# Kernel optimization log

Measured on AMD Instinct MI355X. Metric: run time of the kernel, lower is better.

The kernel has to match this reference:

```python
"""One layer of a hybrid bidirectional encoder trunk applied to two request batches
with the same parameter arrays.

Layer (pre-norm, plain residuals):
  xn = RMSNorm(x)
  [q|k|v|u|Bg|Cg|gate_logits] = xn @ w_in                (one combined projection)
  a  = 2-D neighbourhood attention(q, k, v) over the token grid (8 heads x 64)
  c  = Bg * conv3_depthwise(Cg * u)                        (short gated conv, 512 ch)
  g_a, g_c = sigmoid(gate_logits + b_gate)                 (per-channel, D_MODEL wide)
  x  = x + (g_a * (a @ w_attn_branch) + g_c * (c @ w_conv_branch)) @ w_out
  x  = x + SwiGLU(RMSNorm(x))
y = RMSNorm_final(x)

Inputs : x_prompt (BATCH, SEQ, D_MODEL), x_sample (DEC_BATCH, DEC_SEQ, D_MODEL), weights.
Outputs: (y_prompt (BATCH, SEQ, D_MODEL), y_sample (DEC_BATCH, DEC_SEQ, D_MODEL)).
"""
import jax, jax.numpy as jnp
from jax import lax
import numpy as np

D_MODEL = 1024
BATCH = 8
SEQ = 8192
DEPTH = 1
DEC_BATCH = 2
DEC_SEQ = 8192

GRID_W = 64
N_HEADS = 8
HEAD_DIM = 64
D_ATTN = N_HEADS * HEAD_DIM
D_CONV = 512
CONV_W = 3
WIN_ROWS_MAX = 8
WIN_COLS = 16
COL_BLOCK = 16
KEY_COL_BLOCK = COL_BLOCK + WIN_COLS
N_COL_BLOCKS = GRID_W // COL_BLOCK
N_BRANCHES = 2
D_IN_PROJ = 3 * D_ATTN + 3 * D_CONV + N_BRANCHES * D_MODEL
D_FF = ((8 * D_MODEL + 3 * 256 - 1) // (3 * 256)) * 256
RMS_EPS = 1e-6
NEG_INF = -1e30


def rms_norm(x, g):
    xf = x.astype(jnp.float32)
    y = xf * lax.rsqrt(jnp.mean(xf * xf, axis=-1, keepdims=True) + RMS_EPS)
    return (y * g.astype(jnp.float32)).astype(x.dtype)


def neighbourhood_attention(q, k, v, rpb):
    """q, k, v: (B, L, D_ATTN); rpb: (N_HEADS, 2*WIN_ROWS_MAX-1, 2*WIN_COLS-1).
    Each query attends to the clamped min(8, ROWS) x 16 window of grid neighbours.
    Keys/values are gathered per query grid row: the row band via dynamic_slice,
    then a 32-column key block per 16-column query block, masked to the exact window."""
    bsz, seq_len, _ = q.shape
    rows = seq_len // GRID_W
    wr = min(WIN_ROWS_MAX, rows)
    qg = q.reshape(bsz, rows, N_COL_BLOCKS, COL_BLOCK, N_HEADS, HEAD_DIM)
    kg = k.reshape(bsz, rows, GRID_W, N_HEADS, HEAD_DIM)
    vg = v.reshape(bsz, rows, GRID_W, N_HEADS, HEAD_DIM)

    j = np.arange(N_COL_BLOCKS)
    kcol = np.clip(j * COL_BLOCK - WIN_COLS // 2, 0, GRID_W - KEY_COL_BLOCK)[:, None] + np.arange(KEY_COL_BLOCK)[None, :]
    qcol = j[:, None] * COL_BLOCK + np.arange(COL_BLOCK)[None, :]
    cstart = np.clip(qcol - WIN_COLS // 2, 0, GRID_W - WIN_COLS)
    valid = (kcol[:, None, :] >= cstart[:, :, None]) & (kcol[:, None, :] < cstart[:, :, None] + WIN_COLS)
    col_idx = np.clip(kcol[:, None, :] - qcol[:, :, None] + WIN_COLS - 1, 0, 2 * WIN_COLS - 2)
    valid = jnp.asarray(valid)
    rpb_cols = rpb[:, :, col_idx]
    scale = HEAD_DIM ** -0.5

    def row_step(r):
        rs = jnp.clip(r - wr // 2, 0, rows - wr)
        qb = lax.dynamic_index_in_dim(qg, r, axis=1, keepdims=False)
        kr = lax.dynamic_slice_in_dim(kg, rs, wr, axis=1)
        vr = lax.dynamic_slice_in_dim(vg, rs, wr, axis=1)
        kb = kr[:, :, kcol]
        vb = vr[:, :, kcol]
        s = jnp.einsum('bjqhd,bwjkhd->bhjqwk', qb, kb).astype(jnp.float32) * scale
        ri = rs + jnp.arange(wr) - r + (WIN_ROWS_MAX - 1)
        bias = jnp.take(rpb_cols, ri, axis=1).transpose(0, 2, 3, 1, 4)
        s = s + bias[None].astype(jnp.float32)
        s = jnp.where(valid[None, None, :, :, None, :], s, NEG_INF)
        sh = s.shape
        p = jax.nn.softmax(s.reshape(sh[:4] + (wr * KEY_COL_BLOCK,)), axis=-1).reshape(sh)
        return jnp.einsum('bhjqwk,bwjkhd->bjqhd', p.astype(v.dtype), vb)

    out = lax.map(row_step, jnp.arange(rows))
    return out.transpose(1, 0, 2, 3, 4, 5).reshape(bsz, seq_len, D_ATTN)


def short_conv(z, w):
    """Centred depthwise width-3 convolution over positions. z: (B, L, C), w: (3, C)."""
    zp = jnp.pad(z, ((0, 0), (1, 1), (0, 0)))
    return zp[:, :-2] * w[0] + zp[:, 1:-1] * w[1] + zp[:, 2:] * w[2]


def mixer(xn, w_in, b_gate, rpb, conv_w, w_attn_branch, w_conv_branch, w_out):
    proj = jnp.einsum('bld,de->ble', xn, w_in)
    splits = np.cumsum([D_ATTN, D_ATTN, D_ATTN, D_CONV, D_CONV, D_CONV])
    q, k, v, u, bg, cg, gl = jnp.split(proj, splits, axis=-1)
    a = neighbourhood_attention(q, k, v, rpb)
    c = bg * short_conv(cg * u, conv_w)
    gates = jax.nn.sigmoid(gl + b_gate)
    g_a, g_c = jnp.split(gates, 2, axis=-1)
    merged = g_a * jnp.einsum('ble,ed->bld', a, w_attn_branch) + g_c * jnp.einsum('ble,ed->bld', c, w_conv_branch)
    return jnp.einsum('bld,de->ble', merged, w_out)


def swiglu(xn, w_ffn_in, w_ffn_down):
    h = jnp.einsum('bld,df->blf', xn, w_ffn_in)
    gate, up = jnp.split(h, 2, axis=-1)
    return jnp.einsum('blf,fd->bld', jax.nn.silu(gate) * up, w_ffn_down)


def trunk(x, norm_mix_g, w_in, b_gate, rpb, conv_w, w_attn_branch, w_conv_branch, w_out,
          norm_ffn_g, w_ffn_in, w_ffn_down, norm_final_g):
    for i in range(DEPTH):
        x = x + mixer(rms_norm(x, norm_mix_g[i]), w_in[i], b_gate[i], rpb[i], conv_w[i],
                      w_attn_branch[i], w_conv_branch[i], w_out[i])
        x = x + swiglu(rms_norm(x, norm_ffn_g[i]), w_ffn_in[i], w_ffn_down[i])
    return rms_norm(x, norm_final_g)


def setup_inputs(seed: int = 0) -> dict:
    key = jax.random.key(seed)
    ks = jax.random.split(key, 16)
    f32 = jnp.float32
    n = lambda k, shape, s: jax.random.normal(k, shape, f32) * s
    return {
        "x_prompt": n(ks[0], (BATCH, SEQ, D_MODEL), 1.0),
        "x_sample": n(ks[1], (DEC_BATCH, DEC_SEQ, D_MODEL), 1.0),
        "norm_mix_g": 1.0 + n(ks[2], (DEPTH, D_MODEL), 0.02),
        "w_in": n(ks[3], (DEPTH, D_MODEL, D_IN_PROJ), D_MODEL ** -0.5),
        "b_gate": n(ks[4], (DEPTH, N_BRANCHES * D_MODEL), 0.02),
        "rpb": n(ks[5], (DEPTH, N_HEADS, 2 * WIN_ROWS_MAX - 1, 2 * WIN_COLS - 1), 0.5),
        "conv_w": n(ks[6], (DEPTH, CONV_W, D_CONV), CONV_W ** -0.5),
        "w_attn_branch": n(ks[7], (DEPTH, D_ATTN, D_MODEL), D_ATTN ** -0.5),
        "w_conv_branch": n(ks[8], (DEPTH, D_CONV, D_MODEL), D_CONV ** -0.5),
        "w_out": n(ks[9], (DEPTH, D_MODEL, D_MODEL), D_MODEL ** -0.5),
        "norm_ffn_g": 1.0 + n(ks[10], (DEPTH, D_MODEL), 0.02),
        "w_ffn_in": n(ks[11], (DEPTH, D_MODEL, 2 * D_FF), D_MODEL ** -0.5),
        "w_ffn_down": n(ks[12], (DEPTH, D_FF, D_MODEL), D_FF ** -0.5),
        "norm_final_g": 1.0 + n(ks[13], (D_MODEL,), 0.02),
    }


def reference(x_prompt, x_sample, norm_mix_g, w_in, b_gate, rpb, conv_w, w_attn_branch,
              w_conv_branch, w_out, norm_ffn_g, w_ffn_in, w_ffn_down, norm_final_g):
    y_prompt = trunk(x_prompt, norm_mix_g, w_in, b_gate, rpb, conv_w, w_attn_branch, w_conv_branch,
                     w_out, norm_ffn_g, w_ffn_in, w_ffn_down, norm_final_g)
    y_sample = trunk(x_sample, norm_mix_g, w_in, b_gate, rpb, conv_w, w_attn_branch, w_conv_branch,
                     w_out, norm_ffn_g, w_ffn_in, w_ffn_down, norm_final_g)
    return (y_prompt, y_sample)
```

## Files before the change

### kernel.hip

```cpp
#include <hip/hip_runtime.h>
#include <hip/hip_cooperative_groups.h>
#include <cstdio>
#include <cstdint>
namespace cg = cooperative_groups;

#define DI __device__ __forceinline__
#define LAS __attribute__((address_space(3)))
typedef unsigned short bf16_t;
typedef short bf16x8 __attribute__((ext_vector_type(8)));
typedef short s16x4 __attribute__((ext_vector_type(4)));
typedef float f32x4 __attribute__((ext_vector_type(4)));
typedef float f32x2 __attribute__((ext_vector_type(2)));
typedef unsigned u32x4 __attribute__((ext_vector_type(4)));
typedef unsigned u32x2 __attribute__((ext_vector_type(2)));
typedef __bf16 bf16x2n __attribute__((ext_vector_type(2)));

constexpr int M = 81920, MP = 65536, D = 1024, DA = 512, DFF = 2816, SEQ = 8192;
constexpr int NIN = 5120, NMAIN = 4608;
constexpr float RMS_EPS = 1e-6f, LOG2E = 1.4426950408889634f;
constexpr float QSCALE = 0.125f * LOG2E;
constexpr size_t MiB = 1u << 20;
constexpr size_t WS_WIN = 1 * MiB, WS_WA = 11 * MiB, WS_WC = 12 * MiB, WS_WOUT = 13 * MiB, WS_WFI = 15 * MiB, WS_WFD = 26 * MiB;
constexpr size_t WS_RSQ1 = 32 * MiB, WS_RSQ2 = 38 * MiB;
constexpr size_t WS_G = 44 * MiB, WS_Q = 364 * MiB, WS_K = 444 * MiB, WS_VT = 524 * MiB, WS_UBC = 604 * MiB, WS_XN = 844 * MiB;
constexpr size_t WS_AC = WS_XN, WS_MG = WS_Q, WS_X1B = WS_VT, WS_ACT = WS_G, WS_END = 1004 * MiB;
constexpr int LDS_BYTES = 147456, MISC_OFF = 143360;

DI unsigned pk2(float lo, float hi) { f32x2 v = {lo, hi}; return __builtin_bit_cast(unsigned, __builtin_convertvector(v, bf16x2n)); }
DI float bf_lo(unsigned w) { return __uint_as_float(w << 16); }
DI float bf_hi(unsigned w) { return __uint_as_float(w & 0xffff0000u); }
DI float fast_sigmoid(float v) { return __builtin_amdgcn_rcpf(1.0f + __builtin_amdgcn_exp2f(-v * LOG2E)); }

namespace pg8 {
constexpr int BM = 256, BK = 64, HALF = 128, HTB = HALF * BK * 2, STAGE_BYTES = 8 * HTB, NXCD = 8, WGM = 8;
DI int lds_byte(int r, int c) { const int st = (r >> 4) * 2 + (c >> 5), rr = r & 15, cc = c & 31, ob = rr * 64 + cc * 2; return st * 1024 + (ob ^ (((ob >> 9) & 1) << 5)); }
DI void stage_rc(int b, int& R, int& C) { const int st = b / 1024, sb = b % 1024, swz = sb ^ (((sb >> 9) & 1) << 5); R = (st >> 1) * 16 + swz / 64; C = (st & 1) * 32 + (swz % 64) / 2; }
DI int perm32(int rho) { const int n = rho >> 4, i = rho & 15; return 8 * (i >> 2) + 4 * n + (i & 3); }

struct Unit { int pm, pn, kind; };
struct Gemm { const bf16_t* A; const bf16_t* Bt; int M, N, K, lda; };

struct StaticOrder {
    int nM, nN, nwg, G, c;
    DI void init(int M_, int N_, int G_, int c_) { nM = M_ / BM; nN = N_ / BM; nwg = nM * nN; G = G_; c = c_; }
    DI bool next(int i, Unit& u) const {
        const long L = (long)i * G + c; if (L >= nwg) return false;
        int wgid = (int)L; { const int q = nwg / NXCD, r = nwg % NXCD, xcd = wgid % NXCD, off = wgid / NXCD; wgid = (xcd < r ? xcd * (q + 1) : r * (q + 1) + (xcd - r) * q) + off; }
        const int nig = WGM * nN, gid = wgid / nig, fm = gid * WGM, gsz = (nM - fm) < WGM ? (nM - fm) : WGM;
        u.pm = fm + ((wgid % nig) % gsz); u.pn = (wgid % nig) / gsz; u.kind = 0; return true;
    }
    DI const char* a_ptr(const Gemm& g, const Unit& u, size_t tstepA) const { return (const char*)g.A + (size_t)u.pm * tstepA; }
    DI const char* b_ptr(const Gemm& g, const Unit& u, size_t tstepB) const { return (const char*)g.Bt + (size_t)u.pn * tstepB; }
};
struct DualOrder {
    StaticOrder s0, s1; const bf16_t* A1; const bf16_t* Bt1;
    DI bool next(int i, Unit& u) const {
        const long L = (long)i * s0.G + s0.c;
        if (L < s0.nwg) return s0.next(i, u);
        const long L1 = L - s0.nwg; if (L1 >= s1.nwg) return false;
        StaticOrder t = s1; t.c = (int)(L1 % s1.G); const bool ok = t.next((int)(L1 / s1.G), u); u.kind = 1; return ok;
    }
    DI const char* a_ptr(const Gemm& g, const Unit& u, size_t tstepA) const { return (const char*)(u.kind ? A1 : g.A) + (size_t)u.pm * tstepA; }
    DI const char* b_ptr(const Gemm& g, const Unit& u, size_t tstepB) const { return (const char*)(u.kind ? Bt1 : g.Bt) + (size_t)u.pn * tstepB; }
};

template <class Epi, class Sched, bool ALIGN_EPI>
DI void gemm_phase(LAS unsigned char* lds, const Gemm g, const Sched& S, const Epi& E) {
    const int tid = threadIdx.x, wid = __builtin_amdgcn_readfirstlane(tid >> 6), lane = tid & 63, wr = wid >> 2, wc = wid & 3, fr = lane & 15, fq = lane >> 4;
    const int K = g.K, nt = K / BK, lda = g.lda;
    unsigned voffA[2], voffB[2];
#pragma unroll
    for (int i = 0; i < 2; ++i) { int R, C; stage_rc(tid * 16 + i * 8192, R, C); const int Rb = Epi::PERM ? ((R & ~31) + perm32(R & 31)) : R;
        voffA[i] = (unsigned)(R * lda + C) * 2u; voffB[i] = (unsigned)(Rb * K + C) * 2u; }
    const size_t kstep = (size_t)(BK * 2);
    const size_t hstepA = (size_t)HALF * lda * 2, hstepB = (size_t)HALF * K * 2;
    const size_t tstepA = 2 * hstepA, tstepB = 2 * hstepB;
    const unsigned ldsw = (unsigned)wid * 1024u;
    const int aoff = lds_byte(wr * 64 + fr, fq * 8), boff = lds_byte(wc * 32 + fr, fq * 8);
#define PG8_SA(b, h) (((b) * 2 + (h)) * HTB)
#define PG8_SB(b, h) ((4 + (b) * 2 + (h)) * HTB)
#define PG8_STAGE(bufoff, gbase, voff) do { _Pragma("unroll") for (int _i = 0; _i < 2; ++_i) \
        __builtin_amdgcn_global_load_lds((const unsigned*)((const char*)(gbase) + (voff)[_i]), (LAS unsigned*)(lds + (bufoff) + ldsw + _i * 8192), 16, 0, 0); } while (0)
#define PG8_LDA(dst, b, h) do { _Pragma("unroll") for (int m = 0; m < 4; ++m) _Pragma("unroll") for (int k = 0; k < 2; ++k) dst[m][k] = *(const LAS bf16x8*)(lds + PG8_SA(b, h) + aoff + m * 2048 + k * 1024); } while (0)
#define PG8_LDB(dst, b, h) do { _Pragma("unroll") for (int n = 0; n < 2; ++n) _Pragma("unroll") for (int k = 0; k < 2; ++k) dst[n][k] = *(const LAS bf16x8*)(lds + PG8_SB(b, h) + boff + n * 2048 + k * 1024); } while (0)
#define PG8_MMA(ai, bj, At, Bt) do { __builtin_amdgcn_s_setprio(1); _Pragma("unroll") for (int m = 0; m < 4; ++m) _Pragma("unroll") for (int n = 0; n < 2; ++n) _Pragma("unroll") for (int k = 0; k < 2; ++k) \
        acc[ai][bj][m][n] = __builtin_amdgcn_mfma_f32_16x16x32_bf16(Bt[n][k], At[m][k], acc[ai][bj][m][n], 0, 0, 0); __builtin_amdgcn_s_setprio(0); } while (0)
#define PG8_WAIT_V(n) asm volatile("s_waitcnt vmcnt(" #n ")" ::: "memory")
#define PG8_WAIT_L(n) asm volatile("s_waitcnt lgkmcnt(" #n ")" ::: "memory")
#define PG8_BAR __builtin_amdgcn_s_barrier()
#define PG8_SCHED __builtin_amdgcn_sched_barrier(0)
    Unit cur, nxt; int ui = 0;
    if (!S.next(0, cur)) return;
    f32x4 acc[2][2][4][2];
#pragma unroll
    for (int a = 0; a < 2; ++a)
#pragma unroll
        for (int b = 0; b < 2; ++b)
#pragma unroll
            for (int m = 0; m < 4; ++m)
#pragma unroll
                for (int n = 0; n < 2; ++n) acc[a][b][m][n] = (f32x4){0.f, 0.f, 0.f, 0.f};
    bf16x8 At[4][2], B0[2][2], B1[2][2];
    const char* cA = S.a_ptr(g, cur, tstepA); const char* cB = S.b_ptr(g, cur, tstepB);
    PG8_STAGE(PG8_SB(0, 0), cB, voffB); PG8_STAGE(PG8_SB(0, 1), cB + hstepB, voffB); PG8_STAGE(PG8_SA(0, 0), cA, voffA); PG8_STAGE(PG8_SA(0, 1), cA + hstepA, voffA);
    if (wr == 1) PG8_BAR;
    PG8_WAIT_V(2); PG8_BAR;
    PG8_STAGE(PG8_SB(1, 0), cB + kstep, voffB); PG8_STAGE(PG8_SA(1, 0), cA + kstep, voffA); PG8_STAGE(PG8_SB(1, 1), cB + hstepB + kstep, voffB);
    PG8_WAIT_V(6); PG8_BAR;
    for (;;) {
        const bool has_next = S.next(ui + 1, nxt);
        const char* nA = has_next ? S.a_ptr(g, nxt, tstepA) : cA; const char* nB = has_next ? S.b_ptr(g, nxt, tstepB) : cB;
        for (int t = 0; t < nt; t += 2) {
            const bool last = (t == nt - 2);
            const char* a1 = cA + (size_t)(t + 1) * kstep;
            const char* a2 = last ? nA : cA + (size_t)(t + 2) * kstep; const char* b2 = last ? nB : cB + (size_t)(t + 2) * kstep;
            const char* a3 = a2 + kstep; const char* b3 = b2 + kstep;
            if constexpr (Epi::MID) { if (t == (nt >> 1)) E.mid(acc, cur, wr, wc, fr, fq); }
            PG8_LDB(B0, 0, 0); PG8_LDB(B1, 0, 1); PG8_SCHED; PG8_LDA(At, 0, 0); PG8_STAGE(PG8_SA(1, 1), a1 + hstepA, voffA);
            PG8_WAIT_V(8); PG8_WAIT_L(0); PG8_BAR; PG8_MMA(0, 0, At, B0); PG8_MMA(0, 1, At, B1); PG8_BAR; PG8_SCHED;
            PG8_LDA(At, 0, 1); PG8_STAGE(PG8_SB(0, 0), b2, voffB); PG8_STAGE(PG8_SB(0, 1), b2 + hstepB, voffB); PG8_STAGE(PG8_SA(0, 0), a2, voffA);
            PG8_WAIT_V(8); PG8_WAIT_L(0); PG8_BAR; PG8_MMA(1, 0, At, B0); PG8_MMA(1, 1, At, B1); PG8_BAR; PG8_SCHED;
            PG8_LDB(B0, 1, 0); PG8_LDB(B1, 1, 1); PG8_SCHED; PG8_LDA(At, 1, 0); PG8_STAGE(PG8_SA(0, 1), a2 + hstepA, voffA);
            PG8_WAIT_V(8); PG8_WAIT_L(0); PG8_BAR; PG8_MMA(0, 0, At, B0); PG8_MMA(0, 1, At, B1); PG8_BAR; PG8_SCHED;
            PG8_LDA(At, 1, 1); PG8_STAGE(PG8_SB(1, 0), b3, voffB); PG8_STAGE(PG8_SB(1, 1), b3 + hstepB, voffB); PG8_STAGE(PG8_SA(1, 0), a3, voffA);
            PG8_WAIT_V(8); PG8_WAIT_L(0); PG8_BAR; PG8_MMA(1, 0, At, B0); PG8_MMA(1, 1, At, B1); PG8_BAR; PG8_SCHED;
        }
        if constexpr (ALIGN_EPI) { if (wr == 0) PG8_BAR; }
        E(acc, cur, wr, wc, fr, fq);
        if (!has_next) break;
#pragma unroll
        for (int a = 0; a < 2; ++a)
#pragma unroll
// ... 48 lines not shown
                        unsigned q0[4], q1[4];
#pragma unroll
                        for (int e = 0; e < 4; ++e) { q0[e] = (unsigned)fmaxf(fast_sigmoid(v0[e]) * 255.0f + 0.5f, 1.0f); q1[e] = (unsigned)fmaxf(fast_sigmoid(v1[e]) * 255.0f + 0.5f, 1.0f); }
                        u32x2 w; w.x = q0[0] | (q0[1] << 8) | (q0[2] << 16) | (q0[3] << 24); w.y = q1[0] | (q1[1] << 8) | (q1[2] << 16) | (q1[3] << 24);
                        *(u32x2*)((unsigned char*)G + (size_t)(row0 + ai * 128 + m * 16) * 2048 + gcol + cl + bj * 128) = w;
                    } else { v0 = v0 * sc; v1 = v1 * sc;
                        u32x4 w; w.x = pk2(v0[0], v0[1]); w.y = pk2(v0[2], v0[3]); w.z = pk2(v1[0], v1[1]); w.w = pk2(v1[2], v1[3]);
                        *(u32x4*)(rowp + bj * 128) = w; } } }
    }
};
struct EpiVT {
    static constexpr bool MID = false;
    static constexpr bool PERM = true;
    bf16_t* VT;
    DI void operator()(const f32x4 (&acc)[2][2][4][2], const Unit& u, int wr, int wc, int fr, int fq) const {
        const int ch0 = u.pm * 256 + wr * 64 + fr, tokl = u.pn * 256 + wc * 32 + 8 * fq;
#pragma unroll
        for (int ai = 0; ai < 2; ++ai)
#pragma unroll
            for (int m = 0; m < 4; ++m) { const int ch = ch0 + ai * 128 + m * 16, h = ch >> 6, d = ch & 63;
#pragma unroll
                for (int bj = 0; bj < 2; ++bj) { const int tok = tokl + bj * 128, b = tok >> 13, t = tok & 8191, row = t >> 6, col = t & 63;
                    const f32x4 v0 = acc[ai][bj][m][0], v1 = acc[ai][bj][m][1];
                    u32x4 w; w.x = pk2(v0[0], v0[1]); w.y = pk2(v0[2], v0[3]); w.z = pk2(v1[0], v1[1]); w.w = pk2(v1[2], v1[3]);
                    *(u32x4*)(VT + ((((size_t)(b * 8 + h) * 128 + row) * 64 + d) * 64 + col)) = w; } }
    }
};
struct EpiP1 {
    static constexpr bool PERM = true, MID = false;
    EpiProj ep; EpiVT ev;
    DI void operator()(const f32x4 (&acc)[2][2][4][2], const Unit& u, int wr, int wc, int fr, int fq) const { if (u.kind) ev(acc, u, wr, wc, fr, fq); else ep(acc, u, wr, wc, fr, fq); }
};
struct EpiMerge {
    static constexpr bool PERM = true, MID = true;
    bf16_t* MG; const unsigned char* G;
    DI void mid(f32x4 (&acc)[2][2][4][2], const Unit& u, int wr, int wc, int fr, int fq) const {
        int row0 = u.pm * 256 + wr * 64 + fr, c0 = u.pn * 256 + wc * 32 + 8 * fq;
        asm volatile("" : "+v"(row0), "+v"(c0));
#pragma unroll
        for (int ai = 0; ai < 2; ++ai) {
            u32x2 ga[4][2], gc[4][2];
#pragma unroll
            for (int m = 0; m < 4; ++m)
#pragma unroll
                for (int bj = 0; bj < 2; ++bj) { const unsigned char* gp = G + (size_t)(row0 + ai * 128 + m * 16) * 2048 + c0 + bj * 128;
                    ga[m][bj] = *(const u32x2*)gp; gc[m][bj] = *(const u32x2*)(gp + 1024); }
#pragma unroll
            for (int m = 0; m < 4; ++m)
#pragma unroll
                for (int bj = 0; bj < 2; ++bj) { const u32x2 a = ga[m][bj], c = gc[m][bj];
#pragma unroll
                    for (int e = 0; e < 4; ++e) {
                        acc[ai][bj][m][0][e] *= (float)((a.x >> (8 * e)) & 0xffu) * __builtin_amdgcn_rcpf((float)((c.x >> (8 * e)) & 0xffu));
                        acc[ai][bj][m][1][e] *= (float)((a.y >> (8 * e)) & 0xffu) * __builtin_amdgcn_rcpf((float)((c.y >> (8 * e)) & 0xffu)); } }
            asm volatile("" ::: "memory");
        }
    }
    DI void operator()(const f32x4 (&acc)[2][2][4][2], const Unit& u, int wr, int wc, int fr, int fq) const {
        const int row0 = u.pm * 256 + wr * 64 + fr, c0 = u.pn * 256 + wc * 32 + 8 * fq;
        constexpr float I255 = 1.0f / 255.0f;
        u32x2 gc[2][4][2];
#pragma unroll
        for (int ai = 0; ai < 2; ++ai)
#pragma unroll
            for (int m = 0; m < 4; ++m)
#pragma unroll
                for (int bj = 0; bj < 2; ++bj) gc[ai][m][bj] = *(const u32x2*)(G + (size_t)(row0 + ai * 128 + m * 16) * 2048 + 1024 + c0 + bj * 128);
#pragma unroll
        for (int ai = 0; ai < 2; ++ai)
#pragma unroll
            for (int m = 0; m < 4; ++m)
#pragma unroll
                for (int bj = 0; bj < 2; ++bj) { const u32x2 c = gc[ai][m][bj];
                    f32x4 v0 = acc[ai][bj][m][0], v1 = acc[ai][bj][m][1];
#pragma unroll
                    for (int e = 0; e < 4; ++e) { v0[e] *= (float)((c.x >> (8 * e)) & 0xffu) * I255; v1[e] *= (float)((c.y >> (8 * e)) & 0xffu) * I255; }
                    u32x4 w; w.x = pk2(v0[0], v0[1]); w.y = pk2(v0[2], v0[3]); w.z = pk2(v1[0], v1[1]); w.w = pk2(v1[2], v1[3]);
                    *(u32x4*)(MG + (size_t)(row0 + ai * 128 + m * 16) * 1024 + c0 + bj * 128) = w; }
    }
};
struct EpiResid {
    static constexpr bool MID = false;
    static constexpr bool PERM = false;
    const float* xp; const float* xs; bf16_t* XB; float* RSQ; int inplace;
    DI void operator()(const f32x4 (&acc)[2][2][4][2], const Unit& u, int wr, int wc, int fr, int fq) const {
        const int row0 = u.pm * 256 + wr * 64 + fr, c0 = u.pn * 256 + wc * 32 + 4 * fq;
#pragma unroll
        for (int ai = 0; ai < 2; ++ai) {
            f32x4 xv[4][2][2];
            if (inplace) {
#pragma unroll
                for (int m = 0; m < 4; ++m) { const bf16_t* bp = XB + (size_t)(row0 + ai * 128 + m * 16) * 1024 + c0;
#pragma unroll
                    for (int bj = 0; bj < 2; ++bj)
#pragma unroll
                        for (int n = 0; n < 2; ++n) { const u32x2 w = *(const u32x2*)(bp + bj * 128 + n * 16); xv[m][bj][n] = (f32x4){bf_lo(w.x), bf_hi(w.x), bf_lo(w.y), bf_hi(w.y)}; } }
            } else {
#pragma unroll
                for (int m = 0; m < 4; ++m) { const int row = row0 + ai * 128 + m * 16;
                    const float* bp = (row < MP ? xp + (size_t)row * 1024 : xs + (size_t)(row - MP) * 1024) + c0;
#pragma unroll
                    for (int bj = 0; bj < 2; ++bj)
#pragma unroll
                        for (int n = 0; n < 2; ++n) xv[m][bj][n] = *(const f32x4*)(bp + bj * 128 + n * 16); }
            }
#pragma unroll
            for (int m = 0; m < 4; ++m) { const int row = row0 + ai * 128 + m * 16;
                float ss = 0.f;
#pragma unroll
                for (int bj = 0; bj < 2; ++bj)
#pragma unroll
                    for (int n = 0; n < 2; ++n) { const int c = c0 + bj * 128 + n * 16;
                        const f32x4 o = xv[m][bj][n] + acc[ai][bj][m][n];
                        u32x2 w; w.x = pk2(o[0], o[1]); w.y = pk2(o[2], o[3]); *(u32x2*)(XB + (size_t)row * 1024 + c) = w;
                        ss += (o[0] * o[0] + o[1] * o[1]) + (o[2] * o[2] + o[3] * o[3]); }
                ss += __shfl_xor(ss, 16); ss += __shfl_xor(ss, 32);
                if (fq == 0) RSQ[(size_t)row * 16 + u.pn * 4 + wc] = ss; }
        }
    }
};
struct EpiFfnIn {
    static constexpr bool MID = false;
    static constexpr bool PERM = true;
    bf16_t* ACT; const float* RSQ;
    DI void operator()(const f32x4 (&acc)[2][2][4][2], const Unit& u, int wr, int wc, int fr, int fq) const {
        const int row0 = u.pm * 256 + wr * 64 + fr, c0 = u.pn * 128 + wc * 32 + 8 * fq;
        f32x4 pr[2][4];
#pragma unroll
        for (int ai = 0; ai < 2; ++ai)
#pragma unroll
            for (int m = 0; m < 4; ++m) pr[ai][m] = *(const f32x4*)(RSQ + (size_t)(row0 + ai * 128 + m * 16) * 16 + 4 * fq);
#pragma unroll
        for (int ai = 0; ai < 2; ++ai)
#pragma unroll
            for (int m = 0; m < 4; ++m) { const size_t row = (size_t)(row0 + ai * 128 + m * 16);
                const f32x4 q = pr[ai][m];
                float s = (q[0] + q[1]) + (q[2] + q[3]); s += __shfl_xor(s, 16); s += __shfl_xor(s, 32);
                const float rs = 1.0f / sqrtf(s * (1.0f / 1024.0f) + RMS_EPS);
                float o[8];
#pragma unroll
                for (int n = 0; n < 2; ++n)
#pragma unroll
                    for (int e = 0; e < 4; ++e) { const float gt = acc[ai][0][m][n][e] * rs, up = acc[ai][1][m][n][e] * rs; o[4 * n + e] = gt * fast_sigmoid(gt) * up; }
                u32x4 w; w.x = pk2(o[0], o[1]); w.y = pk2(o[2], o[3]); w.z = pk2(o[4], o[5]); w.w = pk2(o[6], o[7]);
                *(u32x4*)(ACT + row * DFF + c0) = w; }
    }
};

DI float wave_sum(float v) {
#pragma unroll
    for (int o = 1; o < 64; o <<= 1) v += __shfl_xor(v, o);
    return v;
}
DI void transpose_item(const float* W, int K, int N, int srccol0, const float* ks, bf16_t* WT, int dstrow0, int kb, LAS float* scr, int lane, int ldw = 0, int koff = 0) {
    if (ldw == 0) ldw = K;
    const int k0 = 64 * kb;
#pragma unroll 8
    for (int i = 0; i < 32; ++i) { const int kk = 2 * i + (lane >> 5); float v = W[(size_t)(k0 + kk) * N + srccol0 + (lane & 31)]; if (ks) v *= ks[k0 + kk]; scr[kk * 33 + (lane & 31)] = v; }
    asm volatile("s_waitcnt lgkmcnt(0)" ::: "memory");
    const int c = lane & 7;
#pragma unroll
    for (int j = 0; j < 4; ++j) { const int n = (lane >> 3) + 8 * j; const LAS float* s = scr + (8 * c) * 33 + n;
        u32x4 o; o.x = pk2(s[0 * 33], s[1 * 33]); o.y = pk2(s[2 * 33], s[3 * 33]); o.z = pk2(s[4 * 33], s[5 * 33]); o.w = pk2(s[6 * 33], s[7 * 33]);
        *(u32x4*)(WT + (size_t)(dstrow0 + n) * ldw + koff + k0 + 8 * c) = o; }
    asm volatile("s_waitcnt lgkmcnt(0)" ::: "memory");
}

struct Params { const float* in[14]; float* out; unsigned char* ws; int ph_lo, ph_hi; };

DI void p0_prologue(const Params& p, LAS unsigned char* lds, int gw, int NGW, int wave, int lane) {
    unsigned char* ws = p.ws;
    LAS float* scr = (LAS float*)(lds + wave * 16384);
    const float *w_in = p.in[3], *wa = p.in[7], *wc = p.in[8], *wout = p.in[9], *gffn = p.in[10], *wfi = p.in[11], *wfd = p.in[12];
    constexpr int I_IN = 16 * (NIN / 32), I_A = 8 * 32, I_C = 8 * 32, I_O = 16 * 32, I_FI = 16 * (2 * DFF / 32), I_FD = (DFF / 64) * 32;
    constexpr int NITEMS = I_IN + I_A + I_C + I_O + I_FI + I_FD;
    for (int it = gw; it < NITEMS; it += NGW) {
        int r = it;
        if (r < I_IN) { const int nblk = NIN / 32, kb = r / nblk, n0 = 32 * (r % nblk);
            const int src = n0 < 1024 ? n0 : (n0 < NMAIN ? n0 + 512 : n0 - NMAIN + 1024);
            transpose_item(w_in, D, NIN, src, nullptr, (bf16_t*)(ws + WS_WIN), n0, kb, scr, lane); continue; } r -= I_IN;
        if (r < I_A) { transpose_item(wa, DA, D, 32 * (r % 32), nullptr, (bf16_t*)(ws + WS_WA), 32 * (r % 32), r / 32, scr, lane, D, 0); continue; } r -= I_A;
        if (r < I_C) { transpose_item(wc, DA, D, 32 * (r % 32), nullptr, (bf16_t*)(ws + WS_WA), 32 * (r % 32), r / 32, scr, lane, D, DA); continue; } r -= I_C;
        if (r < I_O) { transpose_item(wout, D, D, 32 * (r % 32), nullptr, (bf16_t*)(ws + WS_WOUT), 32 * (r % 32), r / 32, scr, lane); continue; } r -= I_O;
        if (r < I_FI) { const int nblk = 2 * DFF / 32, kb = r / nblk, n0 = 32 * (r % nblk);
            const int pn = n0 >> 8, within = n0 & 255, src = (within >> 7) * DFF + 128 * pn + (within & 127);
            transpose_item(wfi, D, 2 * DFF, src, gffn, (bf16_t*)(ws + WS_WFI), n0, kb, scr, lane); continue; } r -= I_FI;
        transpose_item(wfd, DFF, D, 32 * (r % 32), nullptr, (bf16_t*)(ws + WS_WFD), 32 * (r % 32), r / 32, scr, lane);
    }
    const float* gm = p.in[2];
    bf16_t* XN = (bf16_t*)(ws + WS_XN);
    f32x4 gv[4];
#pragma unroll
    for (int j = 0; j < 4; ++j) gv[j] = *((const f32x4*)gm + lane + 64 * j);
    for (int row = 2 * gw; row < M; row += 2 * NGW) {
        const float* xrow = row < MP ? p.in[0] + (size_t)row * D : p.in[1] + (size_t)(row - MP) * D;
        const f32x4* xr = (const f32x4*)xrow + lane;
        f32x4 v[2][4]; float s0 = 0.f, s1 = 0.f;
#pragma unroll
        for (int j = 0; j < 4; ++j) { v[0][j] = xr[64 * j]; v[1][j] = xr[256 + 64 * j]; }
#pragma unroll
        for (int j = 0; j < 4; ++j) { s0 += (v[0][j][0] * v[0][j][0] + v[0][j][1] * v[0][j][1]) + (v[0][j][2] * v[0][j][2] + v[0][j][3] * v[0][j][3]);
                                      s1 += (v[1][j][0] * v[1][j][0] + v[1][j][1] * v[1][j][1]) + (v[1][j][2] * v[1][j][2] + v[1][j][3] * v[1][j][3]); }
        const float rs0 = 1.0f / sqrtf(wave_sum(s0) * (1.0f / D) + RMS_EPS), rs1 = 1.0f / sqrtf(wave_sum(s1) * (1.0f / D) + RMS_EPS);
        u32x2* o8 = (u32x2*)(XN + (size_t)row * D) + lane;
#pragma unroll
        for (int j = 0; j < 4; ++j) { const f32x4 y0 = v[0][j] * rs0 * gv[j], y1 = v[1][j] * rs1 * gv[j];
            u32x2 w0, w1; w0.x = pk2(y0[0], y0[1]); w0.y = pk2(y0[2], y0[3]); w1.x = pk2(y1[0], y1[1]); w1.y = pk2(y1[2], y1[3]);
            o8[64 * j] = w0; o8[256 + 64 * j] = w1; }
    }
}

constexpr int TAB_PAD = 64;
constexpr int AT_RING_OFF = 16384, AT_SLOT_K = 40 * 144, AT_SLOT_V = 64 * 80, AT_SLOT = AT_SLOT_K + AT_SLOT_V, AT_NSLOT = 11;
static_assert(AT_RING_OFF + AT_NSLOT * AT_SLOT <= 139264, "attention ring fits below the LDS control words");
struct AtStage { const bf16_t* Kb; const bf16_t* VT; int b, h, cbase; };
DI void at_chunk(const AtStage& st, int c, int a, const bf16_t*& g, unsigned& l) {
    const int rowi = c / 640, cc = c - rowi * 640, row = a + rowi, slot = row % AT_NSLOT;
    if (cc < 320) { const int col = cc >> 3, part = cc & 7;
        g = st.Kb + ((size_t)st.b * SEQ + row * 64 + st.cbase + col) * 512 + st.h * 64 + part * 8; l = AT_RING_OFF + slot * AT_SLOT + col * 144 + part * 16; }
    else { const int c2 = cc - 320, d = c2 / 5, part = c2 - d * 5;
        g = st.VT + ((size_t)(st.b * 8 + st.h) * 128 + row) * 4096 + d * 64 + st.cbase + part * 8; l = AT_RING_OFF + slot * AT_SLOT + AT_SLOT_K + d * 80 + part * 16; }
}
template <int NB> DI void at_issue(const AtStage& st, int tid, int a, int n, u32x4 (&buf)[NB]) {
    const int total = n * 640;
#pragma unroll
    for (int k = 0; k < NB; ++k) { const int c = tid + k * 512; if (c < total) { const bf16_t* g; unsigned l; at_chunk(st, c, a, g, l); buf[k] = *(const u32x4*)g; } }
}
template <int NB> DI void at_write(const AtStage& st, LAS unsigned char* lds, int tid, int a, int n, const u32x4 (&buf)[NB]) {
    const int total = n * 640;
#pragma unroll
    for (int k = 0; k < NB; ++k) { const int c = tid + k * 512; if (c < total) { const bf16_t* g; unsigned l; at_chunk(st, c, a, g, l); *(LAS u32x4*)(lds + l) = buf[k]; } }
}
DI int clamp_i(int v, int lo, int hi) { return v < lo ? lo : (v > hi ? hi : v); }
DI void p2_attention(const Params& p, LAS unsigned char* lds, int tid, int wave, int lane, int G, int bx) {
    unsigned char* ws = p.ws;
    const bf16_t* Q = (const bf16_t*)(ws + WS_Q);
    bf16_t* AC = (bf16_t*)(ws + WS_AC);
    const float* rpb = p.in[5];
    LAS float* tab = (LAS float*)lds + TAB_PAD;
    for (int i = tid; i < 8 * 15 * 32 + 2 * TAB_PAD; i += 512) { const int k = i - TAB_PAD; float v = 0.f;
        if (k >= 0 && k < 8 * 15 * 32) { const int h = k / 480, rem = k % 480, ri = rem >> 5, ci = rem & 31; if (ci < 31) v = rpb[(h * 15 + ri) * 31 + ci] * LOG2E; }
        ((LAS float*)lds)[i] = v; }
    __syncthreads();
    const int qi = lane & 15, mq = lane >> 4, jj = wave & 1, rr = wave >> 1;
    constexpr int NUNITS = 10 * 8 * 2 * 8;
    const int per = (NUNITS + G - 1) / G;
    for (int un = bx * per; un < (bx + 1) * per && un < NUNITS; ++un) {
        const int band = un & 7, ch = (un >> 3) & 1, bh = un >> 4, b = bh >> 3, h = bh & 7;
        const int j = 2 * ch + jj, cbase = ch ? 24 : 0, kcol0 = cbase + 8 * jj, qcol = 16 * j + qi;
        const int cstart = clamp_i(qcol - 8, 0, 48), t0 = kcol0 + 4 * mq - cstart, cidx0 = kcol0 + 4 * mq - qcol + 15;
        bool v0[4];
#pragma unroll
        for (int e = 0; e < 4; ++e) v0[e] = (t0 + e >= 0);
        AtStage st{(const bf16_t*)(ws + WS_K), (const bf16_t*)(ws + WS_VT), b, h, cbase};
        const int r0 = band * 16;
        int hi = clamp_i(r0 - 1, 0, 120) + 7;
        bf16x8 qf[2];
        { const int lo = clamp_i(r0 - 4, 0, 120);
          for (int a = lo; a <= hi; a += 4) { const int n = hi - a + 1 < 4 ? hi - a + 1 : 4;
              u32x4 buf[5]; at_issue<5>(st, tid, a, n, buf); at_write<5>(st, lds, tid, a, n, buf); }
          const size_t qtok = (size_t)b * SEQ + (r0 + rr) * 64 + qcol;
#pragma unroll
          for (int ks = 0; ks < 2; ++ks) qf[ks] = *(const bf16x8*)(Q + qtok * 512 + h * 64 + ks * 32 + mq * 8); }
        __syncthreads();
        for (int it = 0; it < 4; ++it) {
            const int r = r0 + 4 * it, q = r + rr;
            u32x4 pf[5]; bf16x8 qn[2]; int nhi = hi;
            if (it < 3) { nhi = clamp_i(r + 3, 0, 120) + 7;
                at_issue<5>(st, tid, hi + 1, nhi - hi, pf);
                const size_t qtn = (size_t)b * SEQ + (q + 4) * 64 + qcol;
#pragma unroll
                for (int ks = 0; ks < 2; ++ks) qn[ks] = *(const bf16x8*)(Q + qtn * 512 + h * 64 + ks * 32 + mq * 8); }
            __builtin_amdgcn_sched_barrier(0);
            const int rs = clamp_i(q - 4, 0, 120);
            const size_t qtok = (size_t)b * SEQ + q * 64 + qcol;
            f32x4 s[8][2];
            { int slot = rs % AT_NSLOT;
#pragma unroll
              for (int w = 0; w < 8; ++w) {
                const LAS unsigned char* kb = lds + AT_RING_OFF + slot * AT_SLOT + (8 * jj + qi) * 144 + mq * 16;
#pragma unroll
                for (int cb = 0; cb < 2; ++cb) {
                    const bf16x8 k0 = *(const LAS bf16x8*)(kb + cb * 16 * 144), k1 = *(const LAS bf16x8*)(kb + cb * 16 * 144 + 64);
                    f32x4 a = __builtin_amdgcn_mfma_f32_16x16x32_bf16(k0, qf[0], (f32x4){0.f, 0.f, 0.f, 0.f}, 0, 0, 0);
                    s[w][cb] = __builtin_amdgcn_mfma_f32_16x16x32_bf16(k1, qf[1], a, 0, 0, 0);
                }
                slot = slot + 1 == AT_NSLOT ? 0 : slot + 1;
              } }
            const LAS float* tb = tab + h * 480 + (rs - q + 7) * 32 + cidx0;
            float mx = -1e30f;
#pragma unroll
// ... 101 lines not shown
}

#define XB_TMO      128
#define XB_XCNT(j)  (256  + 64 * (j))
#define XB_XSUB(j)  (1280 + 64 * (j))
#define XB_XGEN(j)  (2304 + 64 * (j))
#define XB_TOP      3328
#define XB_TOPGEN   3392
#define XCD_BAR_WORDS 3456
#define XB_SPIN_CAP (1u << 18)
DI unsigned xb_ld(unsigned* p)              { return __hip_atomic_load(p, __ATOMIC_RELAXED, __HIP_MEMORY_SCOPE_AGENT); }
DI unsigned xb_add(unsigned* p, unsigned v) { return __hip_atomic_fetch_add(p, v, __ATOMIC_RELAXED, __HIP_MEMORY_SCOPE_AGENT); }
DI unsigned xb_xcc_id() { return (unsigned)__builtin_amdgcn_s_getreg((3 << 11) | 20) & 0xFu; }
#define XB_SPIN(cond, bar) do { unsigned _sp = 0; while (cond) { __builtin_amdgcn_s_sleep(1); \
    if ((++_sp & 255u) == 0u) { if (xb_ld(&(bar)[XB_TMO])) break; if (_sp > XB_SPIN_CAP) { atomicAdd(&(bar)[XB_TMO], 1u); break; } } } } while (0)
struct XcdBarrier { unsigned* bar; unsigned x; volatile LAS unsigned* st; };
DI XcdBarrier xcd_barrier_post(unsigned* bar, volatile LAS unsigned* st) {
    XcdBarrier b; b.bar = bar; b.x = xb_xcc_id(); b.st = st;
    if (threadIdx.x == 0) (void)xb_add(&bar[XB_XCNT(b.x)], 1u);
    return b;
}
DI void xcd_barrier_complete(unsigned* bar, unsigned x, unsigned& nloc, unsigned& nx) {
    const unsigned G = gridDim.x * gridDim.y * gridDim.z;
    unsigned sum, cnt, mine, sp = 0u;
    for (;;) {
        sum = 0u; cnt = 0u; mine = 0u;
#pragma unroll
        for (unsigned j = 0; j < 16; ++j) { const unsigned c = xb_ld(&bar[XB_XCNT(j)]); sum += c; cnt += (c > 0u) ? 1u : 0u; mine = (j == x) ? c : mine; }
        if (sum == G) break;
        __builtin_amdgcn_s_sleep(1);
        if ((++sp & 255u) == 0u) { if (xb_ld(&bar[XB_TMO])) break; if (sp > XB_SPIN_CAP) { atomicAdd(&bar[XB_TMO], 1u); break; } }
    }
    nloc = mine > 0u ? mine : 1u; nx = cnt > 0u ? cnt : 1u;
}
DI void xcd_barrier(const XcdBarrier& b) {
    asm volatile("s_waitcnt vmcnt(0)" ::: "memory");
    __syncthreads();
    if (threadIdx.x == 0) {
        unsigned* bar = b.bar;
        __builtin_amdgcn_s_waitcnt(0);
        unsigned nloc = b.st[0], nx = b.st[1];
        if (nloc == 0u) { xcd_barrier_complete(bar, b.x, nloc, nx); b.st[0] = nloc; b.st[1] = nx; }
        const unsigned old = xb_add(&bar[XB_XSUB(b.x)], 1u);
        const unsigned gen = old / nloc;
        if (old + 1u == (gen + 1u) * nloc) {
            __builtin_amdgcn_fence(__ATOMIC_RELEASE, "agent");
            asm volatile("s_waitcnt vmcnt(0)" ::: "memory");
            const unsigned og = xb_add(&bar[XB_TOP], 1u);
            const unsigned tg = og / nx;
            if (og + 1u == (tg + 1u) * nx) xb_add(&bar[XB_TOPGEN], 1u);
            else XB_SPIN(xb_ld(&bar[XB_TOPGEN]) == tg, bar);
            __builtin_amdgcn_fence(__ATOMIC_ACQUIRE, "agent");
            xb_add(&bar[XB_XGEN(b.x)], 1u);
            asm volatile("s_waitcnt vmcnt(0)" ::: "memory");
        } else {
            XB_SPIN(xb_ld(&bar[XB_XGEN(b.x)]) == gen, bar);
            __builtin_amdgcn_fence(__ATOMIC_ACQUIRE, "agent");
            asm volatile("s_waitcnt vmcnt(0)" ::: "memory");
        }
    }
    __syncthreads();
}

__global__ void __launch_bounds__(512, 2) fwd_megakernel(Params p) {
    extern __shared__ __attribute__((aligned(16))) unsigned char lds_raw[];
    LAS unsigned char* lds = (LAS unsigned char*)lds_raw;
    cg::grid_group grid = cg::this_grid();
    const int tid = threadIdx.x, lane = tid & 63, wave = __builtin_amdgcn_readfirstlane(tid >> 6);
    const int G = gridDim.x, bx = blockIdx.x;
    const int gw = bx * 8 + wave, NGW = G * 8;
    unsigned char* ws = p.ws;
    const int lo = p.ph_lo, hi = p.ph_hi;
#define IN(k) (lo <= (k) && (k) < hi)
#define SEAM(k) do { if (IN(k) && IN((k) + 1)) xcd_barrier(xbar); } while (0)
    volatile LAS unsigned* misc = (volatile LAS unsigned*)(lds + MISC_OFF);
    if (tid < 16) misc[tid] = 0u;
    __syncthreads();
    const XcdBarrier xbar = xcd_barrier_post((unsigned*)ws, misc + 8);
    bf16_t* XN = (bf16_t*)(ws + WS_XN); bf16_t* Wt_in = (bf16_t*)(ws + WS_WIN);

    if (IN(0)) { p0_prologue(p, lds, gw, NGW, wave, lane); }
    SEAM(0);
    if (IN(1)) {
        pg8::Gemm g{XN, Wt_in, M, NMAIN, D, D};
        pg8::DualOrder S; S.s0.init(M, NMAIN, G, bx); S.s1.init(DA, M, G, bx); S.A1 = Wt_in + (size_t)NMAIN * D; S.Bt1 = XN;
        EpiP1 E{EpiProj{(bf16_t*)(ws + WS_Q), (bf16_t*)(ws + WS_K), (bf16_t*)(ws + WS_UBC), (bf16_t*)(ws + WS_G), p.in[4]}, EpiVT{(bf16_t*)(ws + WS_VT)}};
        pg8::gemm_phase<EpiP1, pg8::DualOrder, true>(lds, g, S, E);
    }
    SEAM(1);
    if (IN(2)) { p2_conv(p, bx * 512 + tid, G * 512); p2_attention(p, lds, tid, wave, lane, G, bx); __syncthreads(); }
    SEAM(2);
    if (IN(3)) {
        pg8::Gemm g{(bf16_t*)(ws + WS_AC), (bf16_t*)(ws + WS_WA), M, D, D, D}; pg8::StaticOrder S; S.init(M, D, G, bx);
        EpiMerge E{(bf16_t*)(ws + WS_MG), (const unsigned char*)(ws + WS_G)};
        pg8::gemm_phase<EpiMerge, pg8::StaticOrder, true>(lds, g, S, E);
    }
    SEAM(3);
    if (IN(4)) {
        pg8::Gemm g{(bf16_t*)(ws + WS_MG), (bf16_t*)(ws + WS_WOUT), M, D, D, D}; pg8::StaticOrder S; S.init(M, D, G, bx);
        EpiResid E{p.in[0], p.in[1], (bf16_t*)(ws + WS_X1B), (float*)(ws + WS_RSQ1), 0};
        pg8::gemm_phase<EpiResid, pg8::StaticOrder, true>(lds, g, S, E);
    }
    SEAM(4);
    if (IN(5)) {
        pg8::Gemm g{(bf16_t*)(ws + WS_X1B), (bf16_t*)(ws + WS_WFI), M, 2 * DFF, D, D}; pg8::StaticOrder S; S.init(M, 2 * DFF, G, bx);
        EpiFfnIn E{(bf16_t*)(ws + WS_ACT), (const float*)(ws + WS_RSQ1)};
        pg8::gemm_phase<EpiFfnIn, pg8::StaticOrder, true>(lds, g, S, E);
    }
    SEAM(5);
    if (IN(6)) {
        pg8::Gemm g{(bf16_t*)(ws + WS_ACT), (bf16_t*)(ws + WS_WFD), M, D, DFF, DFF}; pg8::StaticOrder S; S.init(M, D, G, bx);
        EpiResid E{nullptr, nullptr, (bf16_t*)(ws + WS_X1B), (float*)(ws + WS_RSQ2), 1};
        pg8::gemm_phase<EpiResid, pg8::StaticOrder, true>(lds, g, S, E);
    }
    SEAM(6);
    if (IN(7)) { p7_final(p, gw, NGW, lane); }
    if (p.ph_hi > 1000) grid.sync();
#undef IN
#undef SEAM
}

extern "C" void kernel_launch(void* const* d_in, const int* in_sizes, int n_in, void* d_out, int out_size, void* d_ws, size_t ws_size, hipStream_t stream) {
    static int grid_blocks = 0;
    if (grid_blocks == 0) {
        if (n_in != 14 || in_sizes[0] != MP * D || in_sizes[1] != (M - MP) * D || out_size != M * D || ws_size < WS_END) {
            fprintf(stderr, "kernel_launch: unexpected shapes / workspace (n_in %d, ws %zu); nothing launched\n", n_in, ws_size); grid_blocks = -1; return; }
        int dev = 0, cus = 0, per_cu = 0;
        (void)hipGetDevice(&dev);
        (void)hipDeviceGetAttribute(&cus, hipDeviceAttributeMultiprocessorCount, dev);
        (void)hipFuncSetAttribute((const void*)fwd_megakernel, hipFuncAttributeMaxDynamicSharedMemorySize, LDS_BYTES);
        (void)hipOccupancyMaxActiveBlocksPerMultiprocessor(&per_cu, (const void*)fwd_megakernel, 512, LDS_BYTES);
        (void)hipGetLastError();
        if (per_cu < 1) per_cu = 1;
        grid_blocks = cus * per_cu;
    }
    if (grid_blocks < 0) return;
    if (hipMemsetAsync(d_ws, 0, 16384, stream) != hipSuccess) { fprintf(stderr, "kernel_launch: memset of the barrier words failed\n"); return; }
    Params p{};
    for (int i = 0; i < 14; ++i) p.in[i] = (const float*)d_in[i];
    p.out = (float*)d_out; p.ws = (unsigned char*)d_ws; p.ph_lo = 0; p.ph_hi = 8;
    void* args[] = {&p};
    hipError_t e = hipLaunchCooperativeKernel((const void*)fwd_megakernel, dim3(grid_blocks), dim3(512), args, LDS_BYTES, stream);
    if (e != hipSuccess) fprintf(stderr, "cooperative launch failed: %s (grid %d)\n", hipGetErrorString(e), grid_blocks);
}
```

Baseline: 2.919 ms.

## Reconstruct residual from normalized bf16 input and split V-transpose GEMM schedule

The first residual epilogue no longer reads the fp32 input x. It rebuilds x from the bf16 normalized activations XN, dividing by the stored per-row rsqrt and the RMS gain, which halves the residual read traffic. The attention/conv output buffer moves so that XN survives until that phase. Phase 1 now runs the main projection GEMM and the V-transpose GEMM as two separate phases, the latter with a custom static order tuned for a 256-block grid. The trade-off is extra rounding error: the residual becomes bf16(x*r*g)/(r*g) instead of the exact x.

```diff
diff --git a/kernel.hip b/kernel.hip
--- a/kernel.hip
+++ b/kernel.hip
@@ -23,7 +23,7 @@
 constexpr size_t WS_WIN = 1 * MiB, WS_WA = 11 * MiB, WS_WC = 12 * MiB, WS_WOUT = 13 * MiB, WS_WFI = 15 * MiB, WS_WFD = 26 * MiB;
 constexpr size_t WS_RSQ1 = 32 * MiB, WS_RSQ2 = 38 * MiB;
 constexpr size_t WS_G = 44 * MiB, WS_Q = 364 * MiB, WS_K = 444 * MiB, WS_VT = 524 * MiB, WS_UBC = 604 * MiB, WS_XN = 844 * MiB;
-constexpr size_t WS_AC = WS_XN, WS_MG = WS_Q, WS_X1B = WS_VT, WS_ACT = WS_G, WS_END = 1004 * MiB;
+constexpr size_t WS_AC = WS_G + 160 * MiB, WS_MG = WS_Q, WS_X1B = WS_VT, WS_ACT = WS_G, WS_RSX = 43 * MiB, WS_END = 1004 * MiB;
 constexpr int LDS_BYTES = 147456, MISC_OFF = 143360;
 
 DI unsigned pk2(float lo, float hi) { f32x2 v = {lo, hi}; return __builtin_bit_cast(unsigned, __builtin_convertvector(v, bf16x2n)); }
@@ -48,6 +48,17 @@
         int wgid = (int)L; { const int q = nwg / NXCD, r = nwg % NXCD, xcd = wgid % NXCD, off = wgid / NXCD; wgid = (xcd < r ? xcd * (q + 1) : r * (q + 1) + (xcd - r) * q) + off; }
         const int nig = WGM * nN, gid = wgid / nig, fm = gid * WGM, gsz = (nM - fm) < WGM ? (nM - fm) : WGM;
         u.pm = fm + ((wgid % nig) % gsz); u.pn = (wgid % nig) / gsz; u.kind = 0; return true;
+    }
+    DI const char* a_ptr(const Gemm& g, const Unit& u, size_t tstepA) const { return (const char*)g.A + (size_t)u.pm * tstepA; }
+    DI const char* b_ptr(const Gemm& g, const Unit& u, size_t tstepB) const { return (const char*)g.Bt + (size_t)u.pn * tstepB; }
+};
+struct VtOrder {
+    int G, c;
+    DI bool next(int i, Unit& u) const {
+        int L;
+        if (G == 256) { if (c >= 128) { if (i >= 3) return false; L = (c - 128) + 128 * i; } else { if (i >= 2) return false; L = 384 + c + 128 * i; } }
+        else { L = i * G + c; if (L >= 640) return false; }
+        u.pn = L >> 1; u.pm = L & 1; u.kind = 1; return true;
     }
     DI const char* a_ptr(const Gemm& g, const Unit& u, size_t tstepA) const { return (const char*)g.A + (size_t)u.pm * tstepA; }
     DI const char* b_ptr(const Gemm& g, const Unit& u, size_t tstepB) const { return (const char*)g.Bt + (size_t)u.pn * tstepB; }
@@ -262,7 +273,7 @@
 struct EpiResid {
     static constexpr bool MID = false;
     static constexpr bool PERM = false;
-    const float* xp; const float* xs; bf16_t* XB; float* RSQ; int inplace;
+    const bf16_t* XN; const float* RSX; const float* IG; bf16_t* XB; float* RSQ; int inplace;
     DI void operator()(const f32x4 (&acc)[2][2][4][2], const Unit& u, int wr, int wc, int fr, int fq) const {
         const int row0 = u.pm * 256 + wr * 64 + fr, c0 = u.pn * 256 + wc * 32 + 4 * fq;
 #pragma unroll
@@ -277,12 +288,12 @@
                         for (int n = 0; n < 2; ++n) { const u32x2 w = *(const u32x2*)(bp + bj * 128 + n * 16); xv[m][bj][n] = (f32x4){bf_lo(w.x), bf_hi(w.x), bf_lo(w.y), bf_hi(w.y)}; } }
             } else {
 #pragma unroll
-                for (int m = 0; m < 4; ++m) { const int row = row0 + ai * 128 + m * 16;
-                    const float* bp = (row < MP ? xp + (size_t)row * 1024 : xs + (size_t)(row - MP) * 1024) + c0;
+                for (int m = 0; m < 4; ++m) { const int row = row0 + ai * 128 + m * 16; const bf16_t* bp = XN + (size_t)row * 1024 + c0; const float ir = 1.0f / RSX[row];
 #pragma unroll
                     for (int bj = 0; bj < 2; ++bj)
 #pragma unroll
-                        for (int n = 0; n < 2; ++n) xv[m][bj][n] = *(const f32x4*)(bp + bj * 128 + n * 16); }
+                        for (int n = 0; n < 2; ++n) { const u32x2 w = *(const u32x2*)(bp + bj * 128 + n * 16); const f32x4 ig = *(const f32x4*)(IG + c0 + bj * 128 + n * 16);
+                            xv[m][bj][n] = (f32x4){bf_lo(w.x), bf_hi(w.x), bf_lo(w.y), bf_hi(w.y)} * ir * ig; } }
             }
 #pragma unroll
             for (int m = 0; m < 4; ++m) { const int row = row0 + ai * 128 + m * 16;
@@ -367,6 +378,7 @@
             transpose_item(wfi, D, 2 * DFF, src, gffn, (bf16_t*)(ws + WS_WFI), n0, kb, scr, lane); continue; } r -= I_FI;
         transpose_item(wfd, DFF, D, 32 * (r % 32), nullptr, (bf16_t*)(ws + WS_WFD), 32 * (r % 32), r / 32, scr, lane);
     }
+    if (gw < 4) { float* ig = (float*)(ws + WS_RSX) + M; const f32x4 gq = *((const f32x4*)p.in[2] + gw * 64 + lane); *((f32x4*)ig + gw * 64 + lane) = (f32x4){1.0f / gq[0], 1.0f / gq[1], 1.0f / gq[2], 1.0f / gq[3]}; }
     const float* gm = p.in[2];
     bf16_t* XN = (bf16_t*)(ws + WS_XN);
     f32x4 gv[4];
@@ -387,6 +399,7 @@
         for (int j = 0; j < 4; ++j) { const f32x4 y0 = v[0][j] * rs0 * gv[j], y1 = v[1][j] * rs1 * gv[j];
             u32x2 w0, w1; w0.x = pk2(y0[0], y0[1]); w0.y = pk2(y0[2], y0[3]); w1.x = pk2(y1[0], y1[1]); w1.y = pk2(y1[2], y1[3]);
             o8[64 * j] = w0; o8[256 + 64 * j] = w1; }
+        if (lane == 0) { float* rsx = (float*)(ws + WS_RSX); rsx[row] = rs0; rsx[row + 1] = rs1; }
     }
 }
 
@@ -654,10 +667,12 @@
     if (IN(0)) { p0_prologue(p, lds, gw, NGW, wave, lane); }
     SEAM(0);
     if (IN(1)) {
-        pg8::Gemm g{XN, Wt_in, M, NMAIN, D, D};
-        pg8::DualOrder S; S.s0.init(M, NMAIN, G, bx); S.s1.init(DA, M, G, bx); S.A1 = Wt_in + (size_t)NMAIN * D; S.Bt1 = XN;
-        EpiP1 E{EpiProj{(bf16_t*)(ws + WS_Q), (bf16_t*)(ws + WS_K), (bf16_t*)(ws + WS_UBC), (bf16_t*)(ws + WS_G), p.in[4]}, EpiVT{(bf16_t*)(ws + WS_VT)}};
-        pg8::gemm_phase<EpiP1, pg8::DualOrder, true>(lds, g, S, E);
+        { pg8::Gemm g{XN, Wt_in, M, NMAIN, D, D}; pg8::StaticOrder S; S.init(M, NMAIN, G, bx);
+          EpiProj E{(bf16_t*)(ws + WS_Q), (bf16_t*)(ws + WS_K), (bf16_t*)(ws + WS_UBC), (bf16_t*)(ws + WS_G), p.in[4]};
+          pg8::gemm_phase<EpiProj, pg8::StaticOrder, true>(lds, g, S, E); }
+        { pg8::Gemm g{Wt_in + (size_t)NMAIN * D, XN, DA, M, D, D}; pg8::VtOrder S{G, bx};
+          EpiVT E{(bf16_t*)(ws + WS_VT)};
+          pg8::gemm_phase<EpiVT, pg8::VtOrder, true>(lds, g, S, E); }
     }
     SEAM(1);
     if (IN(2)) { p2_conv(p, bx * 512 + tid, G * 512); p2_attention(p, lds, tid, wave, lane, G, bx); __syncthreads(); }
@@ -670,7 +685,7 @@
     SEAM(3);
     if (IN(4)) {
         pg8::Gemm g{(bf16_t*)(ws + WS_MG), (bf16_t*)(ws + WS_WOUT), M, D, D, D}; pg8::StaticOrder S; S.init(M, D, G, bx);
-        EpiResid E{p.in[0], p.in[1], (bf16_t*)(ws + WS_X1B), (float*)(ws + WS_RSQ1), 0};
+        EpiResid E{XN, (const float*)(ws + WS_RSX), (const float*)(ws + WS_RSX) + M, (bf16_t*)(ws + WS_X1B), (float*)(ws + WS_RSQ1), 0};
         pg8::gemm_phase<EpiResid, pg8::StaticOrder, true>(lds, g, S, E);
     }
     SEAM(4);
@@ -682,7 +697,7 @@
     SEAM(5);
     if (IN(6)) {
         pg8::Gemm g{(bf16_t*)(ws + WS_ACT), (bf16_t*)(ws + WS_WFD), M, D, DFF, DFF}; pg8::StaticOrder S; S.init(M, D, G, bx);
-        EpiResid E{nullptr, nullptr, (bf16_t*)(ws + WS_X1B), (float*)(ws + WS_RSQ2), 1};
+        EpiResid E{nullptr, nullptr, nullptr, (bf16_t*)(ws + WS_X1B), (float*)(ws + WS_RSQ2), 1};
         pg8::gemm_phase<EpiResid, pg8::StaticOrder, true>(lds, g, S, E);
     }
     SEAM(6);
```

After: 2.898 ms. No clear change (-0.7%).
